# Optimization experiments

Hardware: AMD Instinct MI355X
Metric: run time of the kernel (lower is better)

The kernel has to match this reference:

```python
import math
import jax, jax.numpy as jnp
from jax import lax

D_MODEL = 1024
BATCH = 32
SEQ = 256
DEPTH = 2
DEC_BATCH = 2
DEC_SEQ = 2048

GRID_W = 64
EPS = 1e-6
H_A = 8
DK = 64
DV = 64
W_A = H_A * DV
QKV_W = 2 * H_A * DK + H_A * DV
CONV_K = 3
CHUNK = 64
W_B = 512
HY_ORDER = 2
HY_EMB = 33
HY_HID = 64
HY_DECAY_TARGET = 1e-2
HY_FAST_PCT = 0.3
HY_SLOW_PCT = 1.5
G_C = 8
DC = 64
W_C = G_C * DC
N_BRANCH = 3
D_FF = ((8 * D_MODEL + 3 * 256 - 1) // (3 * 256)) * 256
OFF_Z = QKV_W
OFF_B = OFF_Z + W_A
OFF_A = OFF_B + 2 * H_A
OFF_HY = OFF_A + 2 * H_A
OFF_FN = OFF_HY + (HY_ORDER + 1) * W_B
OFF_GATE = OFF_FN + W_C
D_IN = OFF_GATE + N_BRANCH * D_MODEL


def rmsnorm(x, g):
    xf = x.astype(jnp.float32)
    y = xf * lax.rsqrt(jnp.mean(xf * xf, axis=-1, keepdims=True) + EPS)
    return (y * g.astype(jnp.float32)).astype(x.dtype)


def l2norm(t):
    return t * lax.rsqrt(jnp.sum(t * t, axis=-1, keepdims=True) + EPS)


def centred_dwconv(x, w):
    k = w.shape[0]
    p = k // 2
    L = x.shape[1]
    xp = jnp.pad(x, ((0, 0), (p, p), (0, 0)))
    out = xp[:, 0:L] * w[0]
    for i in range(1, k):
        out = out + xp[:, i:i + L] * w[i]
    return out


def grid_pos_embed(n_tokens):
    rows = n_tokens // GRID_W
    r = jnp.repeat(jnp.arange(rows), GRID_W).astype(jnp.float32)
    col = jnp.tile(jnp.arange(GRID_W), rows).astype(jnp.float32)
    quarter = D_MODEL // 4
    omega = 1.0 / (10000.0 ** (jnp.arange(quarter, dtype=jnp.float32) / quarter))

    def emb(pos):
        a = pos[:, None] * omega[None, :]
        return jnp.concatenate([jnp.sin(a), jnp.cos(a)], axis=-1)

    return jnp.concatenate([emb(r), emb(col)], axis=-1)


def gated_delta_chunked(q, k, v, g, beta, s0):
    bn, L, H, _ = q.shape
    n = L // CHUNK

    def chunks(t):
        t = t.reshape((bn, n, CHUNK, H) + t.shape[3:])
        return jnp.moveaxis(t, 3, 1)

    q, k, v, g, beta = chunks(q), chunks(k), chunks(v), chunks(g), chunks(beta)
    gc = jnp.cumsum(g, axis=-1)
    idx = jnp.arange(CHUNK)
    incl = idx[:, None] >= idx[None, :]
    strict = idx[:, None] > idx[None, :]
    decay = jnp.exp(jnp.where(incl, gc[..., :, None] - gc[..., None, :], -jnp.inf))
    kb = k * beta[..., None]
    a_low = jnp.where(strict, jnp.einsum('bhnid,bhnjd->bhnij', kb, k) * decay, 0.0)
    m = a_low + jnp.eye(CHUNK, dtype=a_low.dtype)
    u = lax.linalg.triangular_solve(m, v * beta[..., None], left_side=True, lower=True, unit_diagonal=True)
    w = lax.linalg.triangular_solve(m, kb * jnp.exp(gc)[..., None], left_side=True, lower=True, unit_diagonal=True)
    qk = jnp.einsum('bhnid,bhnjd->bhnij', q, k) * decay
    qg = q * jnp.exp(gc)[..., None]
    kg = k * jnp.exp(gc[..., -1:] - gc)[..., None]
    glast = jnp.exp(gc[..., -1])

    def step(s, inp):
        u_n, w_n, qk_n, qg_n, kg_n, gl_n = inp
        v_new = u_n - jnp.einsum('bhcd,bhde->bhce', w_n, s)
        o = jnp.einsum('bhcd,bhde->bhce', qg_n, s) + jnp.einsum('bhij,bhje->bhie', qk_n, v_new)
        s = s * gl_n[..., None, None] + jnp.einsum('bhcd,bhce->bhde', kg_n, v_new)
        return s, o

    xs = (jnp.moveaxis(u, 2, 0), jnp.moveaxis(w, 2, 0), jnp.moveaxis(qk, 2, 0),
          jnp.moveaxis(qg, 2, 0), jnp.moveaxis(kg, 2, 0), jnp.moveaxis(glast, 2, 0))
    s_fin, o = lax.scan(step, s0, xs)
    o = jnp.transpose(o, (1, 0, 3, 2, 4)).reshape(bn, L, H, v.shape[-1])
    return o, s_fin


def delta_mixer(qkv_raw, z, b_raw, a_raw, conv_w, a_log, dt_bias, norm_w, s0):
    bn, L, _ = qkv_raw.shape
    f32 = jnp.float32
    qkv = jax.nn.silu(centred_dwconv(qkv_raw, conv_w).astype(f32))
    q = l2norm(qkv[..., :H_A * DK].reshape(bn, L, H_A, DK)) * (DK ** -0.5)
    k = l2norm(qkv[..., H_A * DK:2 * H_A * DK].reshape(bn, L, H_A, DK))
    v = qkv[..., 2 * H_A * DK:].reshape(bn, L, H_A, DV)
    beta = jax.nn.sigmoid(b_raw.astype(f32))
    g = -jnp.exp(a_log.astype(f32)) * jax.nn.softplus(a_raw.astype(f32) + dt_bias.astype(f32))
    flip = lambda t: t[:, ::-1]
    o_f, s_f = gated_delta_chunked(q, k, v, g[:, :, 0], beta[:, :, 0], s0[:, 0])
    o_b, s_b = gated_delta_chunked(flip(q), flip(k), flip(v), flip(g[:, :, 1]), flip(beta[:, :, 1]), s0[:, 1])
    o = o_f + flip(o_b)
    o = rmsnorm(o, norm_w) * jax.nn.silu(z.astype(f32).reshape(bn, L, H_A, DV))
    return o.reshape(bn, L, W_A), jnp.stack([s_f, s_b], axis=1)


def hyena_filters(L, w1, b1, freq, w2, b2, w3):
    f32 = jnp.float32
    bands = (HY_EMB - 1) // 2
    t = jnp.linspace(0.0, 1.0, L, dtype=f32)[:, None]
    wpos = (2.0 * math.pi / L) * jnp.arange(L, dtype=f32)[:, None]
    fr = jnp.linspace(1e-4, bands - 1, bands, dtype=f32)[None, :]
    zpos = jnp.concatenate([t, jnp.cos(fr * wpos), -jnp.sin(fr * wpos)], axis=-1)
    fq = freq.astype(f32)
    h = jnp.sin(fq * (zpos @ w1.astype(f32) + b1.astype(f32)))
    h = jnp.sin(fq * (h @ w2.astype(f32) + b2.astype(f32)))
    h = h @ w3.astype(f32)
    deltas = jnp.abs(jnp.linspace(math.log(HY_DECAY_TARGET) / HY_SLOW_PCT,
                                  math.log(HY_DECAY_TARGET) / HY_FAST_PCT, W_B, dtype=f32))
    window = jnp.exp(-t * deltas[None, :])
    return h.reshape(L, 2 * HY_ORDER, W_B) * window[:, None, :]


def hyena_mixer(xh, conv_w, w1, b1, freq, w2, b2, w3, bias):
    bn, L, _ = xh.shape
    uc = centred_dwconv(xh, conv_w).astype(jnp.float32)
    x1, x2, v = jnp.split(uc, 3, axis=-1)
    hf = hyena_filters(L, w1, b1, freq, w2, b2, w3)
    hspec = jnp.fft.rfft(hf, n=2 * L, axis=0)
    hk = hspec[:, 0::2] + jnp.conj(hspec[:, 1::2])
    bias = bias.astype(jnp.float32)
    z = v
    for o, gate in enumerate((x1, x2)):
        zs = jnp.fft.rfft(z, n=2 * L, axis=1)
        conv = jnp.fft.irfft(zs * hk[None, :, o], n=2 * L, axis=1)[:, :L]
        z = gate * (conv + bias[o] * z)
    return z


def fourier_mixer(xc):
    bn, L, _ = xc.shape
    y = jnp.fft.fft2(xc.astype(jnp.float32).reshape(bn, L, G_C, DC), axes=(1, 3), norm='ortho').real
    return y.reshape(bn, L, W_C)


def parallel_mixer(h, s0, p):
    bn, L, _ = h.shape
    proj = h @ p['w_in']
    y_a, s_fin = delta_mixer(proj[..., :QKV_W], proj[..., OFF_Z:OFF_B],
                             proj[..., OFF_B:OFF_A].reshape(bn, L, 2, H_A),
                             proj[..., OFF_A:OFF_HY].reshape(bn, L, 2, H_A),
                             p['conv_qkv'], p['a_log'], p['dt_bias'], p['norm_a'], s0)
    y_b = hyena_mixer(proj[..., OFF_HY:OFF_FN], p['conv_hy'], p['hy_w1'], p['hy_b1'], p['hy_freq'],
                      p['hy_w2'], p['hy_b2'], p['hy_w3'], p['hy_bias'])
    y_c = fourier_mixer(proj[..., OFF_FN:OFF_GATE])
    gates = jax.nn.sigmoid(proj[..., OFF_GATE:].astype(jnp.float32)).reshape(bn, L, N_BRANCH, D_MODEL)
    merged = (gates[:, :, 0] * (y_a @ p['w_pa']) + gates[:, :, 1] * (y_b @ p['w_pb'])
              + gates[:, :, 2] * (y_c @ p['w_pc']))
    return merged.astype(h.dtype) @ p['w_o'], s_fin


def swiglu(h, w_gu, w_down):
    gu = h @ w_gu
    gate, up = jnp.split(gu, 2, axis=-1)
    return (jax.nn.silu(gate) * up) @ w_down


def trunk_layer(x, mod, s0, p):
    sh1, sc1, g1, sh2, sc2, g2 = jnp.split(mod, 6, axis=-1)
    h = rmsnorm(x, p['norm1_g']) * (1.0 + sc1) + sh1
    y, s_fin = parallel_mixer(h, s0, p)
    x = x + g1 * y
    h = rmsnorm(x, p['norm2_g']) * (1.0 + sc2) + sh2
    x = x + g2 * swiglu(h, p['w_gu'], p['w_down'])
    return x, s_fin


def setup_inputs(seed: int = 0) -> dict:
    key = jax.random.key(seed)
    keys = list(jax.random.split(key, 32))
    f32 = jnp.float32

    def nrm(shape, scale):
        return jax.random.normal(keys.pop(), shape, f32) * scale

    def gain(shape):
        return 1.0 + nrm(shape, 0.02)

    x_prompt = nrm((BATCH, SEQ, D_MODEL), 1.0)
    x_sample = nrm((DEC_BATCH, DEC_SEQ, D_MODEL), 1.0)
    state_delta = nrm((DEC_BATCH, DEPTH, 2, H_A, DK, DV), 0.1)
    c = nrm((DEC_BATCH, D_MODEL), 1.0)
    c_ctx = nrm((D_MODEL,), 1.0)
    w_mod = nrm((DEPTH, D_MODEL, 6 * D_MODEL), 0.5 * D_MODEL ** -0.5)
    b_mod = nrm((DEPTH, 6 * D_MODEL), 0.01)
    norm1_g = gain((DEPTH, D_MODEL))
    norm2_g = gain((DEPTH, D_MODEL))
    w_in = nrm((DEPTH, D_MODEL, D_IN), D_MODEL ** -0.5)
    conv_qkv = nrm((DEPTH, CONV_K, QKV_W), CONV_K ** -0.5)
    a_log = jnp.log(jax.random.uniform(keys.pop(), (DEPTH, 2, H_A), f32, 1.0, 16.0))
    dt = jnp.exp(jax.random.uniform(keys.pop(), (DEPTH, 2, H_A), f32, math.log(1e-3), math.log(1e-1)))
    dt_bias = dt + jnp.log(-jnp.expm1(-dt))
    norm_a = gain((DEPTH, DV))
    conv_hy = nrm((DEPTH, CONV_K, (HY_ORDER + 1) * W_B), CONV_K ** -0.5)
    hy_w1 = nrm((DEPTH, HY_EMB, HY_HID), HY_EMB ** -0.5)
    hy_b1 = nrm((DEPTH, HY_HID), 0.02)
    hy_freq = gain((DEPTH, HY_HID))
    hy_w2 = nrm((DEPTH, HY_HID, HY_HID), HY_HID ** -0.5)
    hy_b2 = nrm((DEPTH, HY_HID), 0.02)
    hy_w3 = nrm((DEPTH, HY_HID, 2 * HY_ORDER * W_B), 0.02)
    hy_bias = nrm((DEPTH, HY_ORDER, W_B), 0.5)
    w_pa = nrm((DEPTH, W_A, D_MODEL), W_A ** -0.5)
    w_pb = nrm((DEPTH, W_B, D_MODEL), W_B ** -0.5)
    w_pc = nrm((DEPTH, W_C, D_MODEL), W_C ** -0.5)
    w_o = nrm((DEPTH, D_MODEL, D_MODEL), D_MODEL ** -0.5)
    w_gu = nrm((DEPTH, D_MODEL, 2 * D_FF), D_MODEL ** -0.5)
    w_down = nrm((DEPTH, D_FF, D_MODEL), D_FF ** -0.5)
    norm_f = gain((D_MODEL,))
    return {"x_prompt": x_prompt, "x_sample": x_sample, "state_delta": state_delta,
            "c": c, "c_ctx": c_ctx, "w_mod": w_mod, "b_mod": b_mod,
            "norm1_g": norm1_g, "norm2_g": norm2_g, "w_in": w_in, "conv_qkv": conv_qkv,
            "a_log": a_log, "dt_bias": dt_bias, "norm_a": norm_a, "conv_hy": conv_hy,
            "hy_w1": hy_w1, "hy_b1": hy_b1, "hy_freq": hy_freq, "hy_w2": hy_w2,
            "hy_b2": hy_b2, "hy_w3": hy_w3, "hy_bias": hy_bias, "w_pa": w_pa,
            "w_pb": w_pb, "w_pc": w_pc, "w_o": w_o, "w_gu": w_gu, "w_down": w_down,
            "norm_f": norm_f}


def reference(x_prompt, x_sample, state_delta, c, c_ctx, w_mod, b_mod, norm1_g, norm2_g,
              w_in, conv_qkv, a_log, dt_bias, norm_a, conv_hy, hy_w1, hy_b1, hy_freq,
# ... rest of the reference not shown
```

## Files before the change

kernel.hip:

```cpp
#include <hip/hip_runtime.h>
#include <cstdio>
#include <cstdint>

#ifndef MK_PER_PHASE
#define MK_PER_PHASE 0
#endif

#ifndef REPMASK
#define REPMASK 0
#endif
#define NREP(k) (((REPMASK >> (k)) & 1) ? 2 : 1)
#define LAS __attribute__((address_space(3)))
#define GAS __attribute__((address_space(1)))
typedef unsigned short bf16_t;
typedef short bf16x8 __attribute__((ext_vector_type(8)));
typedef float f32x4 __attribute__((ext_vector_type(4)));
typedef float f32x2 __attribute__((ext_vector_type(2)));
typedef unsigned u32x4 __attribute__((ext_vector_type(4)));
typedef unsigned u32x2 __attribute__((ext_vector_type(2)));

constexpr int DM = 1024, NTOK = 12288, NCTX = 8192, LCTX = 256, LLAT = 2048, BCTX = 32, BLAT = 2;
constexpr int HA = 8, QKVW = 1536, DFF = 2816, DIN = 7200;
constexpr int OFF_Z = 1536, OFF_B = 2048, OFF_HY = 2080, OFF_FN = 3616, OFF_GATE = 4128;
constexpr float EPS = 1e-6f;
// ... 6 lines not shown
constexpr size_t WS_TABC = 2 * MiB;
constexpr size_t WS_FILC = 3 * MiB;
constexpr size_t WS_FILL = 5 * MiB;
constexpr size_t WS_TABL = 21 * MiB;
constexpr size_t WS_W = 37 * MiB;
constexpr size_t W_N = WS_W;
constexpr size_t W_S = W_N + 2304 * 1024 * 2;
constexpr size_t W_G = W_S + 2560 * 1024 * 2;
constexpr size_t W_P = W_G + 3072 * 1024 * 2;
constexpr size_t W_O3 = W_P + 3 * 1024 * 512 * 2;
constexpr size_t W_GU = W_O3 + 1024 * 3072 * 2;
constexpr size_t W_DN = W_GU + 5632 * 1024 * 2;
constexpr size_t W_END = W_DN + 1024 * 2816 * 2;
static_assert(W_END <= 78 * MiB, "weights region");
constexpr size_t WS_A0 = 78 * MiB;
constexpr size_t WS_QKV = WS_A0, WS_OF = WS_A0, WS_OB = WS_A0 + 12 * MiB;
constexpr size_t WS_Z = 116 * MiB, WS_YA = WS_Z;
constexpr size_t WS_BA = 114 * MiB;
constexpr size_t WS_YB = 128 * MiB, WS_YC = 140 * MiB;
constexpr size_t WS_A5 = 152 * MiB;
constexpr size_t WS_H = WS_A5;
constexpr size_t WS_HYT = WS_A5 + 24 * MiB;
constexpr size_t WS_XCS = WS_A5 + 60 * MiB;
constexpr size_t WS_XCSL = WS_XCS, WS_XCSC = WS_XCS + 8 * MiB;
constexpr size_t WS_QN = WS_A5, WS_KN = WS_A5 + 12 * MiB;
constexpr size_t WS_U = WS_A5 + 24 * MiB;
constexpr size_t WS_WW = WS_A5 + 48 * MiB;
constexpr size_t WS_QK = WS_A5 + 72 * MiB;
constexpr size_t WS_GC = WS_A5 + 96 * MiB;
constexpr size_t WS_GATE = WS_A5 + 24 * MiB;
constexpr size_t WS_ACT = WS_A5 + 24 * MiB;
// ... 267 lines not shown
    static constexpr bool PERM = true;
    bf16_t* O;
    __device__ __forceinline__ void operator()(const Acc& acc, const Unit& u, int wr, int wc, int fr, int fq) const {
#pragma unroll
        for (int ai = 0; ai < 2; ++ai)
#pragma unroll
            for (int m = 0; m < 4; ++m) { const int row = u.r0 + ai * HALF + wr * 64 + m * 16 + fr;
#pragma unroll
                for (int bj = 0; bj < 2; ++bj) { const int col = u.c0 + bj * HALF + wc * 32 + 8 * fq; const f32x4 v0 = acc[ai][bj][m][0], v1 = acc[ai][bj][m][1];
                    bf16_t* p = O + (size_t)row * 3072 + col; const u32x4 gg = *(const u32x4*)p;
                    u32x4 w; w.x = cvt_pk_bf16(v0[0] * bflo(gg.x), v0[1] * bfhi(gg.x)); w.y = cvt_pk_bf16(v0[2] * bflo(gg.y), v0[3] * bfhi(gg.y));
                    w.z = cvt_pk_bf16(v1[0] * bflo(gg.z), v1[1] * bfhi(gg.z)); w.w = cvt_pk_bf16(v1[2] * bflo(gg.w), v1[3] * bfhi(gg.w));
                    *(u32x4*)p = w; } }
    }
};
struct EpiResid {
    static constexpr bool PERM = false;
    float* X; const float* gate;
    __device__ __forceinline__ void operator()(const Acc& acc, const Unit& u, int wr, int wc, int fr, int fq) const {
        const float* gp = gate + (size_t)mod_idx(u.r0) * 6144;
#pragma unroll
        for (int bj = 0; bj < 2; ++bj)
#pragma unroll
            for (int n = 0; n < 2; ++n) { const int col = u.c0 + bj * HALF + wc * 32 + 16 * n + 4 * fq; const f32x4 gv = *(const f32x4*)(gp + col);
#pragma unroll
                for (int ai = 0; ai < 2; ++ai)
#pragma unroll
                    for (int m = 0; m < 4; ++m) { const int row = u.r0 + ai * HALF + wr * 64 + m * 16 + fr; float* p = X + (size_t)row * DM + col;
                        const f32x4 x = *(const f32x4*)p; *(f32x4*)p = x + gv * acc[ai][bj][m][n]; } }
    }
// ... 78 lines not shown

struct Args { const float* in[N_IN]; float* out; unsigned char* ws; int ph_lo, ph_hi, li, pad; };
struct Frame {
    LAS unsigned char* lds; const float* const* in; float* out; unsigned char* ws; unsigned* ctl;
    int tid, lane, wave, G, bid;
};
__device__ __forceinline__ int q_next(Frame& F, int qid) {
    volatile LAS int* slot = (volatile LAS int*)(F.lds + MISC_OFF + 64);
    __syncthreads();
    if (F.tid == 0) *slot = (int)__hip_atomic_fetch_add(F.ctl + CW_Q + 64 * qid, 1u, RLX_AGENT);
    __syncthreads();
    return *slot;
}

__device__ __forceinline__ void transpose_item(const float* W, int ld_src, int col0, bf16_t* WT, int ld_dst, int dst_k0, int row0, int k0, LAS float* scr, int lane) {
#pragma unroll 8
    for (int i = 0; i < 32; ++i) { const int kk = 2 * i + (lane >> 5); scr[kk * 33 + (lane & 31)] = W[(size_t)(k0 + kk) * ld_src + col0 + (lane & 31)]; }
    LDS_WAIT(); asm volatile("" ::: "memory");
    const int c = lane & 7;
#pragma unroll
    for (int j = 0; j < 4; ++j) { const int n = (lane >> 3) + 8 * j; const LAS float* s = scr + (8 * c) * 33 + n;
        u32x4 o; o.x = pk2(s[0 * 33], s[1 * 33]); o.y = pk2(s[2 * 33], s[3 * 33]); o.z = pk2(s[4 * 33], s[5 * 33]); o.w = pk2(s[6 * 33], s[7 * 33]);
        *(u32x4*)(WT + (size_t)(row0 + n) * ld_dst + dst_k0 + k0 + 8 * c) = o; }
    LDS_WAIT(); asm volatile("" ::: "memory");
}
__device__ __forceinline__ void prep_weights(Frame& F, int l) {
    LAS float* scr = (LAS float*)(F.lds + F.wave * 16384);
    const int gw = F.bid * NWAVES + F.wave, NGW = F.G * NWAVES;
    const float* w_in = F.in[I_WIN] + (size_t)l * DM * DIN;
    unsigned char* ws = F.ws;
    constexpr int NI_QKVZBA = 16 * (2080 / 32), NI_HY = 16 * 48, NI_G = 16 * 96, NI_P = 8 * 32, NI_O = 16 * 32, NI_GU = 16 * 176, NI_DN = 44 * 32;
    constexpr int NITEMS = NI_QKVZBA + NI_HY + NI_G + 3 * NI_P + 3 * NI_O + NI_GU + NI_DN;
// ... 31 lines not shown
#pragma unroll 4
                for (int cp = 0; cp < 64; ++cp) { const float w = tile[kk * 65 + cp]; const int idx = (c * cp) & 63; ac += w * ctab[idx]; as += w * ctab[64 + idx]; }
                bf16_t* d = (bf16_t*)(ws + W_S);
                d[(size_t)(1536 + g * 64 + c) * 1024 + kb * 64 + kk] = (bf16_t)f2bf(ac);
                d[(size_t)(2048 + g * 64 + c) * 1024 + kb * 64 + kk] = (bf16_t)f2bf(as); }
        }
        __syncthreads();
    }
}
__device__ __forceinline__ void prep_filters(Frame& F, int l) {
    LAS float* zp = (LAS float*)F.lds;
    LAS float* h1 = zp + 64 * 33;
    LAS float* h2 = h1 + 64 * 64;
    const float* w1 = F.in[I_HW1] + l * 33 * 64; const float* b1 = F.in[I_HB1] + l * 64; const float* fq = F.in[I_HFREQ] + l * 64;
    const float* w2 = F.in[I_HW2] + l * 64 * 64; const float* b2 = F.in[I_HB2] + l * 64; const float* w3 = F.in[I_HW3] + (size_t)l * 64 * 2048;
    for (int task = F.G - 1 - F.bid; task < 36; task += F.G) {
        const int L = task < 32 ? LLAT : LCTX, t0 = (task < 32 ? task : task - 32) * 64;
        float* fil = (float*)(F.ws + (task < 32 ? WS_FILL : WS_FILC));
        __syncthreads();
        for (int i = F.tid; i < 64 * 33; i += NTHR) { const int tt = i / 33, e = i % 33; const int ti = t0 + tt;
            float v;
            if (e == 0) v = (float)ti / (float)(L - 1);
            else { const int b = (e - 1) & 15; const float fr = 1e-4f + (15.0f - 1e-4f) * (float)b / 15.0f; const float rv = fr * ((float)ti / (float)L);
                   v = e <= 16 ? cos_rev(rv) : -sin_rev(rv); }
            zp[i] = v; }
        __syncthreads();
        for (int i = F.tid; i < 4096; i += NTHR) { const int tt = i >> 6, j = i & 63; float a = b1[j];
            for (int e = 0; e < 33; ++e) a += zp[tt * 33 + e] * w1[e * 64 + j];
            h1[i] = sin_rad(fq[j] * a); }
        __syncthreads();
        for (int i = F.tid; i < 4096; i += NTHR) { const int tt = i >> 6, j = i & 63; float a = b2[j];
            for (int k = 0; k < 64; ++k) a += h1[tt * 64 + k] * w2[k * 64 + j];
            h2[i] = sin_rad(fq[j] * a); }
        __syncthreads();
        for (int q = 0; q < 4; ++q) { const int n = F.tid + 512 * q, c = n & 511;
            float wc[64];
#pragma unroll
            for (int k = 0; k < 64; ++k) wc[k] = w3[(size_t)k * 2048 + n];
            const float dmin = 4.605170185988091f / 1.5f, dmax = 4.605170185988091f / 0.3f;
            const float delta = dmin + (dmax - dmin) * (float)c / 511.0f;
            float* dst = fil + (size_t)n * L + t0;
#pragma unroll 1
            for (int tt = 0; tt < 64; ++tt) { float a = 0.f;
#pragma unroll
                for (int k = 0; k < 64; ++k) a += h2[tt * 64 + k] * wc[k];
                const float tl = (float)(t0 + tt) / (float)(L - 1); dst[tt] = a * expf(-tl * delta); } }
    }
    __syncthreads();
}
__device__ __forceinline__ void prep_mod(Frame& F) {
    LAS float* sc = (LAS float*)F.lds;
    LAS float* red = sc + 3 * 1024;
    __syncthreads();
    for (int i = F.tid; i < 3 * 1024; i += NTHR) { const int mi = i >> 10, k = i & 1023; const float v = mi == 0 ? F.in[I_CCTX][k] : F.in[I_C][(mi - 1) * 1024 + k]; sc[i] = v / (1.f + expf(-v)); }
    __syncthreads();
    float* mod = (float*)(F.ws + WS_MOD);
    for (int task = F.bid; task < 192; task += F.G) {
        const int l = task / 96, j = task % 96, n = j * 64 + F.lane;
        const float* w = F.in[I_WMOD] + (size_t)l * 1024 * 6144 + n;
        float a0 = 0.f, a1 = 0.f, a2 = 0.f;
        const int kb = F.wave * 128;
#pragma unroll 8
        for (int k = 0; k < 128; ++k) { const float wv = w[(size_t)(kb + k) * 6144]; a0 += sc[kb + k] * wv; a1 += sc[1024 + kb + k] * wv; a2 += sc[2048 + kb + k] * wv; }
        red[(F.wave * 3 + 0) * 64 + F.lane] = a0; red[(F.wave * 3 + 1) * 64 + F.lane] = a1; red[(F.wave * 3 + 2) * 64 + F.lane] = a2;
        __syncthreads();
        if (F.tid < 192) { const int mi = F.tid >> 6, ln = F.tid & 63; float s = F.in[I_BMOD][l * 6144 + j * 64 + ln];
            for (int w8 = 0; w8 < 8; ++w8) s += red[(w8 * 3 + mi) * 64 + ln];
            mod[((size_t)l * 3 + mi) * 6144 + j * 64 + ln] = s; }
        __syncthreads();
    }
}
__device__ __forceinline__ void prep_x_tables(Frame& F) {
    const int gt = F.bid * NTHR + F.tid, NG = F.G * NTHR;
    for (int i = gt; i < NTOK * DM / 4; i += NG) {
        const int row = i >> 8, c4 = (i & 255) * 4;
        f32x4 v;
        if (row < NCTX) v = *(const f32x4*)(F.in[I_XP] + (size_t)row * DM + c4);
// ... 125 lines not shown
                const float gv[4] = {bflo(gx.x), bfhi(gx.x), bflo(gx.y), bfhi(gx.y)}, zv[4] = {bflo(zz.x), bfhi(zz.x), bflo(zz.y), bfhi(zz.y)};
                float y[4];
#pragma unroll
                for (int e = 0; e < 4; ++e) y[e] = gv[e] * (acc[4 * g + e] + (o == 0 ? bias0 : bias1) * zv[e]);
                if (o == 0) *(LAS u32x2*)(lds + HY_ZP2 + zo) = (u32x2){pk2(y[0], y[1]), pk2(y[2], y[3])};
                else {
#pragma unroll
                    for (int e = 0; e < 4; ++e) yb[(size_t)(row0 + p + e) * 512 + c] = (bf16_t)f2bf(y[e]); } }
        }
        __syncthreads();
    }
}

__device__ __forceinline__ int kpos32(int k) { return (k & ~31) | (((k >> 2) & 3) << 3) | (((k >> 4) & 1) << 2) | (k & 3); }
__device__ __forceinline__ size_t chunk_lin(int s, int n) { return (size_t)(s < 32 ? s * 4 + n : 128 + (s - 32) * 32 + n); }
__device__ __forceinline__ void d1_task(Frame& F, int l, int s, int h, int n) {
    LAS bf16_t* qb = (LAS bf16_t*)F.lds;
    LAS bf16_t* kb = qb + 64 * 72;
    LAS float* kf = (LAS float*)(kb + 64 * 72);
    LAS float* vf = kf + 4096;
    LAS float* ATf = vf + 4096;
    LAS float* ATb = ATf + 4096;
    LAS float* sm = ATb + 4096;
    LAS float* betaf = sm, *betab = sm + 64, *gcf = sm + 128, *gcb = sm + 192;
    int tid_ = F.tid; asm volatile("" : "+v"(tid_));
    const int tid = tid_, lane = tid & 63, wave = __builtin_amdgcn_readfirstlane(tid >> 6);
    const int L = seq_len(s), row0 = seq_start(s) + n * 64, tpos0 = n * 64;
    const bf16_t* qkv = (const bf16_t*)(F.ws + WS_QKV);
    const float* cw = F.in[I_CONVQKV] + (size_t)l * 3 * QKVW;
    const size_t cl = chunk_lin(s, n);
    __syncthreads();
    {
        const int t = tid >> 3, sub = tid & 7, tp = tpos0 + t;
        const float m0 = tp > 0 ? 1.f : 0.f, m2 = tp < L - 1 ? 1.f : 0.f;
#pragma unroll
        for (int part = 0; part < 3; ++part) {
            const int ch = part * 512 + h * 64 + sub * 8;
            const bf16_t* src = qkv + (size_t)(row0 + t) * QKVW + ch;
            const u32x4 r1 = *(const u32x4*)src, r0 = *(const u32x4*)(tp > 0 ? src - QKVW : src), r2 = *(const u32x4*)(tp < L - 1 ? src + QKVW : src);
            const f32x4 w0a = *(const f32x4*)(cw + ch), w0b = *(const f32x4*)(cw + ch + 4), w1a = *(const f32x4*)(cw + QKVW + ch), w1b = *(const f32x4*)(cw + QKVW + ch + 4),
                        w2a = *(const f32x4*)(cw + 2 * QKVW + ch), w2b = *(const f32x4*)(cw + 2 * QKVW + ch + 4);
            const unsigned a0[4] = {r0.x, r0.y, r0.z, r0.w}, a1[4] = {r1.x, r1.y, r1.z, r1.w}, a2[4] = {r2.x, r2.y, r2.z, r2.w};
            const float w0[8] = {w0a[0], w0a[1], w0a[2], w0a[3], w0b[0], w0b[1], w0b[2], w0b[3]}, w1[8] = {w1a[0], w1a[1], w1a[2], w1a[3], w1b[0], w1b[1], w1b[2], w1b[3]},
                        w2[8] = {w2a[0], w2a[1], w2a[2], w2a[3], w2b[0], w2b[1], w2b[2], w2b[3]};
            float v[8]; float ss = 0.f;
#pragma unroll
            for (int e = 0; e < 8; ++e) { const float x0 = (e & 1) ? bfhi(a0[e >> 1]) : bflo(a0[e >> 1]), x1 = (e & 1) ? bfhi(a1[e >> 1]) : bflo(a1[e >> 1]), x2 = (e & 1) ? bfhi(a2[e >> 1]) : bflo(a2[e >> 1]);
                float a = x1 * w1[e] + m0 * x0 * w0[e] + m2 * x2 * w2[e]; a = a / (1.f + __expf(-a)); v[e] = a; ss += a * a; }
            if (part < 2) { ss += __shfl_xor(ss, 1); ss += __shfl_xor(ss, 2); ss += __shfl_xor(ss, 4);
                const float rs = (part == 0 ? 0.125f : 1.0f) / sqrtf(ss + EPS);
#pragma unroll
                for (int e = 0; e < 8; ++e) v[e] *= rs; }
            if (part == 2) { *(LAS f32x4*)(vf + t * 64 + sub * 8) = (f32x4){v[0], v[1], v[2], v[3]}; *(LAS f32x4*)(vf + t * 64 + sub * 8 + 4) = (f32x4){v[4], v[5], v[6], v[7]}; }
            else { const u32x4 pk = (u32x4){pk2(v[0], v[1]), pk2(v[2], v[3]), pk2(v[4], v[5]), pk2(v[6], v[7])};
                *(LAS u32x4*)((part == 0 ? qb : kb) + t * 72 + sub * 8) = pk;
                if (part == 0) { bf16_t* qo = (bf16_t*)(F.ws + WS_QN) + (size_t)(row0 + t) * 512 + h * 64;
                    *(u32x2*)(qo + kpos32(sub * 8)) = (u32x2){pk.x, pk.y}; *(u32x2*)(qo + kpos32(sub * 8 + 4)) = (u32x2){pk.z, pk.w}; }
                else { *(LAS f32x4*)(kf + t * 64 + sub * 8) = (f32x4){v[0], v[1], v[2], v[3]}; *(LAS f32x4*)(kf + t * 64 + sub * 8 + 4) = (f32x4){v[4], v[5], v[6], v[7]}; } }
        }
    }
    if (wave < 2) { const int dir = wave, t = lane; const float* ba = (const float*)(F.ws + WS_BA) + (size_t)(row0 + t) * 32;
        const float braw = ba[dir * 8 + h], araw = ba[16 + dir * 8 + h];
        const float al = F.in[I_ALOG][l * 16 + dir * 8 + h], dtb = F.in[I_DTB][l * 16 + dir * 8 + h];
        const float xx = araw + dtb; const float sp = xx > 20.f ? xx : log1pf(expf(xx));
        float a = -expf(al) * sp;
#pragma unroll
        for (int o = 1; o < 64; o <<= 1) { const float y = dir == 0 ? __shfl_up(a, o) : __shfl_down(a, o); if (dir == 0 ? (lane >= o) : (lane + o < 64)) a += y; }
        (dir == 0 ? betaf : betab)[t] = 1.f / (1.f + expf(-braw)); (dir == 0 ? gcf : gcb)[t] = a;
        ((float*)(F.ws + WS_GC))[((size_t)(dir * 8 + h) * 192 + cl) * 64 + t] = a; }
    __syncthreads();
    {
        const int prod = wave >> 2, ti = (wave >> 1) & 1, tj = wave & 1, r = lane & 31, hh = lane >> 5;
        const LAS bf16_t* Am = kb + (32 * ti + r) * 72 + 8 * hh; const LAS bf16_t* Bm = (prod == 0 ? kb : qb) + (32 * tj + r) * 72 + 8 * hh;
        f32x16 acc;
#pragma unroll
        for (int e = 0; e < 16; ++e) acc[e] = 0.f;
#pragma unroll
        for (int ks = 0; ks < 4; ++ks) acc = __builtin_amdgcn_mfma_f32_32x32x16_bf16(*(const LAS bf16x8*)(Am + 16 * ks), *(const LAS bf16x8*)(Bm + 16 * ks), acc, 0, 0, 0);
        const int col = 32 * tj + r;
        const size_t offF = ((size_t)(0 * 8 + h) * 192 + cl) * 4096, offB = ((size_t)(1 * 8 + h) * 192 + cl) * 4096;
        if (prod == 0) {
            const int j = col; const float gfj = gcf[j], gbj = gcb[j];
#pragma unroll
            for (int g = 0; g < 4; ++g) { const int i4 = 32 * ti + 8 * g + 4 * hh; float ff[4], fb[4];
#pragma unroll
                for (int e = 0; e < 4; ++e) { const int i = i4 + e; const float v = acc[4 * g + e];
                    ff[e] = i > j ? betaf[i] * v * __expf(gcf[i] - gfj) : 0.f; fb[e] = i < j ? betab[i] * v * __expf(gcb[i] - gbj) : 0.f; }
                *(LAS f32x4*)(ATf + j * 64 + i4) = (f32x4){ff[0], ff[1], ff[2], ff[3]};
                *(LAS f32x4*)(ATb + (63 - j) * 64 + (60 - i4)) = (f32x4){fb[3], fb[2], fb[1], fb[0]}; }
        } else {
            const int i = col; const float gfi = gcf[i], gbi = gcb[i]; bf16_t* QKo = (bf16_t*)(F.ws + WS_QK);
#pragma unroll
            for (int g = 0; g < 4; ++g) { const int j4 = 32 * ti + 8 * g + 4 * hh; float ff[4], fb[4];
#pragma unroll
                for (int e = 0; e < 4; ++e) { const int j = j4 + e; const float v = acc[4 * g + e];
                    ff[e] = i >= j ? v * __expf(gfi - gcf[j]) : 0.f; fb[e] = i <= j ? v * __expf(gbi - gcb[j]) : 0.f; }
                const int pj = kpos32(j4);
                *(u32x2*)(QKo + offF + (size_t)i * 64 + pj) = (u32x2){pk2(ff[0], ff[1]), pk2(ff[2], ff[3])};
                *(u32x2*)(QKo + offB + (size_t)i * 64 + pj) = (u32x2){pk2(fb[0], fb[1]), pk2(fb[2], fb[3])}; }
        }
    }
    __syncthreads();
    const size_t offF = ((size_t)(0 * 8 + h) * 192 + cl) * 4096, offB = ((size_t)(1 * 8 + h) * 192 + cl) * 4096;
    if (wave >= 4) {
        const int t2 = tid - 256, d = t2 >> 2, cg = t2 & 3; bf16_t* kt = (bf16_t*)(F.ws + WS_KN) + ((size_t)h * 192 + cl) * 4096 + d * 64;
#pragma unroll
        for (int g = 0; g < 4; ++g) { const int c = 16 * cg + 4 * g;
            const unsigned w0 = (unsigned)kb[(c + 0) * 72 + d] | ((unsigned)kb[(c + 1) * 72 + d] << 16), w1 = (unsigned)kb[(c + 2) * 72 + d] | ((unsigned)kb[(c + 3) * 72 + d] << 16);
            *(u32x2*)(kt + kpos32(c)) = (u32x2){w0, w1}; }
    } else {
        const int c = lane;
        int dmask = (wave >> 1) * 63, isw = wave & 1;
        asm volatile("" : "+v"(dmask), "+v"(isw));
        const bool bdir = dmask != 0, bw = isw != 0;
        const LAS float* AT = ATf + (bdir ? 4096 : 0);
        const LAS float* bet = betaf + (bdir ? 64 : 0); const LAS float* gcc = gcf + (bdir ? 64 : 0);
        const LAS float* srcm = (bw ? kf : vf) + c;
        float x[64];
#pragma unroll
        for (int p = 0; p < 64; ++p) { const int t = p ^ dmask; const float be = bet[t]; const float eg = __expf(gcc[t]);
            x[p] = srcm[t * 64] * (bw ? be * eg : be); }
#pragma unroll
        for (int j = 0; j < 63; ++j) { const float xj = x[j];
#pragma unroll
            for (int i = j + 1; i < 64; ++i) x[i] -= AT[j * 64 + i] * xj;
            if ((j & 3) == 3) __builtin_amdgcn_sched_barrier(0); }
        __builtin_amdgcn_sched_barrier(0);
        int dmask2 = dmask; asm volatile("" : "+v"(dmask2));
        const size_t offD = bdir ? offB : offF;
        if (!bw) {
            bf16_t* dst = (bf16_t*)(F.ws + WS_U) + offD + (size_t)c * 64;
#pragma unroll
            for (int g = 0; g < 8; ++g) { unsigned w[4];
#pragma unroll
                for (int k = 0; k < 4; ++k) { const float a = x[8 * g + 2 * k], b = x[8 * g + 2 * k + 1]; w[k] = pk2(bdir ? b : a, bdir ? a : b); }
                const u32x4 o = bdir ? (u32x4){w[3], w[2], w[1], w[0]} : (u32x4){w[0], w[1], w[2], w[3]};
                *(u32x4*)(dst + (bdir ? 56 - 8 * g : 8 * g)) = o; }
        } else {
            bf16_t* dst = (bf16_t*)(F.ws + WS_WW) + offD + kpos32(c);
#pragma unroll
            for (int p = 0; p < 64; ++p) dst[(p ^ dmask2) * 64] = (bf16_t)f2bf(-x[p]);
// ... 129 lines not shown
        if (IN(pb + 2)) {
            for (int rep = 0; rep < NREP(12); ++rep) { PHASE_FRAME(); Gemm g{4096, 8192, 8192}; SchedFourL S{(const char*)(ws + WS_TABL), (const char*)(ws + WS_XCSL), P.bid};
              EpiScaleBf16 E{(bf16_t*)(ws + WS_YC), 512, 1.0f / sqrtf(64.0f * 2048.0f)};
              gemm_phase<EpiScaleBf16, SchedFourL, true, true>(ring, g, S, E); }
            { PHASE_FRAME(); Gemm g{512, 1024, 1024}; SchedFourC S{(const char*)(ws + WS_TABC), (const char*)(ws + WS_XCSC), P.bid - 32};
              EpiScaleBf16 E{(bf16_t*)(ws + WS_YC), 512, 1.0f / sqrtf(64.0f * 256.0f)};
              gemm_phase<EpiScaleBf16, SchedFourC, true, true>(ring, g, S, E); }
            for (int rep = 0; rep < NREP(2); ++rep) { PHASE_FRAME(); __syncthreads();
              for (int t = q_next(P, 2 * l + 0 + 4 * rep); t < 1536; t = q_next(P, 2 * l + 0 + 4 * rep)) {
                if (t < 512) hyena_task(P, l, t, 0);
                else { const int tt = t - 512; hyena_task(P, l, tt >> 1, 1 + (tt & 1)); }
              } }
        }
        SEAM(pb + 2);
        if (IN(pb + 3)) for (int rep = 0; rep < NREP(3); ++rep) { PHASE_FRAME();
            for (int t = P.bid; t < 1536; t += P.G) {
                int s, h, n;
                if (t < 1024) { s = t >> 5; h = (t >> 2) & 7; n = t & 3; } else { const int tt = t - 1024; s = 32 + (tt >> 8); h = (tt >> 5) & 7; n = tt & 31; }
                d1_task(P, l, s, h, n);
            }
        }
        SEAM(pb + 3);
        if (IN(pb + 4)) for (int rep = 0; rep < NREP(4); ++rep) { PHASE_FRAME();
            const int gw = P.wave * P.G + P.bid, NW = NWAVES * P.G;
            if (gw < 128) { d2_wave_task(P, l, 32 + (gw >> 6), (gw >> 3) & 7, (gw >> 2) & 1, gw & 3); }
            else for (int tt = gw - 128; tt < 2048; tt += NW - 128) d2_wave_task(P, l, tt >> 6, (tt >> 3) & 7, (tt >> 2) & 1, tt & 3);
        }
        SEAM(pb + 4);
        if (IN(pb + 5)) { PHASE_FRAME(); phase_combine(P, l); phase_norm(P, P.in[I_N1G] + l * DM, MODL, 0, 1024, (bf16_t*)(ws + WS_H)); }
        SEAM(pb + 5);
        if (IN(pb + 6)) for (int rep = 0; rep < NREP(6); ++rep) { PHASE_FRAME(); Gemm g{1024, 2048, 2048}; Sched2D S{(const char*)(ws + WS_H), (const char*)(ws + W_G), (size_t)256 * 2048, (size_t)256 * 2048, 48, 12, P.G, P.bid, 0, 0};
            EpiGate E{(bf16_t*)(ws + WS_GATE)};
            gemm_phase<EpiGate, Sched2D, true, true>(ring, g, S, E); }
        SEAM(pb + 6);
        if (IN(pb + 7)) { PHASE_FRAME(); Gemm g{512, 1024, 1024};
            static_assert(WS_YB == WS_YA + 12 * MiB && WS_YC == WS_YB + 12 * MiB, "y buffers 12 MiB apart");
            SchedMerge S{(const char*)(ws + WS_YA), (const char*)(ws + W_P), P.G, P.bid};
            EpiMerge E{(bf16_t*)(ws + WS_GATE)};
            gemm_phase<EpiMerge, SchedMerge, true, true>(ring, g, S, E); }
        SEAM(pb + 7);
        if (IN(pb + 8)) { PHASE_FRAME(); Gemm g{3072, 6144, 6144}; Sched2D S{(const char*)(ws + WS_GATE), (const char*)(ws + W_O3), (size_t)256 * 6144, (size_t)256 * 6144, 48, 4, P.G, P.bid, 0, 0};
            EpiResid E{P.out, MODL + 2048};
            gemm_phase<EpiResid, Sched2D, false, true>(ring, g, S, E); }
        SEAM(pb + 8);
        if (IN(pb + 9)) { PHASE_FRAME(); phase_norm(P, P.in[I_N2G] + l * DM, MODL, 3072, 4096, (bf16_t*)(ws + WS_H)); }
        SEAM(pb + 9);
        if (IN(pb + 10)) for (int rep = 0; rep < NREP(10); ++rep) { PHASE_FRAME(); Gemm g{1024, 2048, 2048}; Sched2D S{(const char*)(ws + WS_H), (const char*)(ws + W_GU), (size_t)256 * 2048, (size_t)256 * 2048, 48, 22, P.G, P.bid, 0, 0};
            EpiGU E{(bf16_t*)(ws + WS_ACT)};
            gemm_phase<EpiGU, Sched2D, true, true>(ring, g, S, E); }
        SEAM(pb + 10);
        if (IN(pb + 11)) { PHASE_FRAME(); Gemm g{DFF, DFF * 2, DFF * 2}; Sched2D S{(const char*)(ws + WS_ACT), (const char*)(ws + W_DN), (size_t)256 * DFF * 2, (size_t)256 * DFF * 2, 48, 4, P.G, P.bid, 0, 0};
            EpiResid E{P.out, MODL + 5120};
            gemm_phase<EpiResid, Sched2D, false, true>(ring, g, S, E); }
        SEAM(pb + 11);
    }
    if (IN(25)) { PHASE_FRAME(); phase_final(P); }
// ... 27 lines not shown
```

Before: 2.680 ms.

## Pre-sum gated branch outputs before W_O, split d1 across half-blocks, tweak prep loops

The merge phase now runs three per-branch projections that accumulate gated outputs into a single 1024-wide bf16 buffer. The output GEMM then shrinks from K=3072 to K=1024, which removes two thirds of its MACs. The d1 DeltaNet chunk task now runs two chunks per block, one per half-block of four waves, with v stored as bf16 and the triangular solve reading A rows through readlane broadcasts instead of LDS loads. Smaller changes batch the transpose loads into registers, split hyena filter tasks four ways and unroll the modulation loop further. The risks are extra bf16 rounding in the accumulated merge, three serialized merge passes, and more register pressure in the solve.

```diff
diff --git a/kernel.hip b/kernel.hip
--- a/kernel.hip
+++ b/kernel.hip
@@ -44,7 +44,7 @@
 constexpr size_t W_END = W_DN + 1024 * 2816 * 2;
 static_assert(W_END <= 78 * MiB, "weights region");
 constexpr size_t WS_A0 = 78 * MiB;
-constexpr size_t WS_QKV = WS_A0, WS_OF = WS_A0, WS_OB = WS_A0 + 12 * MiB;
+constexpr size_t WS_QKV = WS_A0, WS_OF = WS_A0, WS_OB = WS_A0 + 12 * MiB, WS_MRG = WS_A0;
 constexpr size_t WS_Z = 116 * MiB, WS_YA = WS_Z;
 constexpr size_t WS_BA = 114 * MiB;
 constexpr size_t WS_YB = 128 * MiB, WS_YC = 140 * MiB;
@@ -342,6 +342,23 @@
                     *(u32x4*)p = w; } }
     }
 };
+struct EpiMergeAcc {
+    static constexpr bool PERM = true;
+    bf16_t* M; const bf16_t* G; int gcol0; int first;
+    __device__ __forceinline__ void operator()(const Acc& acc, const Unit& u, int wr, int wc, int fr, int fq) const {
+#pragma unroll
+        for (int ai = 0; ai < 2; ++ai)
+#pragma unroll
+            for (int m = 0; m < 4; ++m) { const int row = u.r0 + ai * HALF + wr * 64 + m * 16 + fr;
+#pragma unroll
+                for (int bj = 0; bj < 2; ++bj) { const int col = u.c0 + bj * HALF + wc * 32 + 8 * fq; const f32x4 v0 = acc[ai][bj][m][0], v1 = acc[ai][bj][m][1];
+                    const u32x4 gg = *(const u32x4*)(G + (size_t)row * 3072 + gcol0 + col); bf16_t* p = M + (size_t)row * 1024 + col;
+                    float o[8] = {v0[0] * bflo(gg.x), v0[1] * bfhi(gg.x), v0[2] * bflo(gg.y), v0[3] * bfhi(gg.y), v1[0] * bflo(gg.z), v1[1] * bfhi(gg.z), v1[2] * bflo(gg.w), v1[3] * bfhi(gg.w)};
+                    if (!first) { const u32x4 mm = *(const u32x4*)p; o[0] += bflo(mm.x); o[1] += bfhi(mm.x); o[2] += bflo(mm.y); o[3] += bfhi(mm.y); o[4] += bflo(mm.z); o[5] += bfhi(mm.z); o[6] += bflo(mm.w); o[7] += bfhi(mm.w); }
+                    u32x4 w; w.x = cvt_pk_bf16(o[0], o[1]); w.y = cvt_pk_bf16(o[2], o[3]); w.z = cvt_pk_bf16(o[4], o[5]); w.w = cvt_pk_bf16(o[6], o[7]);
+                    *(u32x4*)p = w; } }
+    }
+};
 struct EpiResid {
     static constexpr bool PERM = false;
     float* X; const float* gate;
@@ -450,8 +467,11 @@
 }
 
 __device__ __forceinline__ void transpose_item(const float* W, int ld_src, int col0, bf16_t* WT, int ld_dst, int dst_k0, int row0, int k0, LAS float* scr, int lane) {
-#pragma unroll 8
-    for (int i = 0; i < 32; ++i) { const int kk = 2 * i + (lane >> 5); scr[kk * 33 + (lane & 31)] = W[(size_t)(k0 + kk) * ld_src + col0 + (lane & 31)]; }
+    float tv[32];
+#pragma unroll
+    for (int i = 0; i < 32; ++i) tv[i] = W[(size_t)(k0 + 2 * i + (lane >> 5)) * ld_src + col0 + (lane & 31)];
+#pragma unroll
+    for (int i = 0; i < 32; ++i) scr[(2 * i + (lane >> 5)) * 33 + (lane & 31)] = tv[i];
     LDS_WAIT(); asm volatile("" ::: "memory");
     const int c = lane & 7;
 #pragma unroll
@@ -513,7 +533,8 @@
     LAS float* h2 = h1 + 64 * 64;
     const float* w1 = F.in[I_HW1] + l * 33 * 64; const float* b1 = F.in[I_HB1] + l * 64; const float* fq = F.in[I_HFREQ] + l * 64;
     const float* w2 = F.in[I_HW2] + l * 64 * 64; const float* b2 = F.in[I_HB2] + l * 64; const float* w3 = F.in[I_HW3] + (size_t)l * 64 * 2048;
-    for (int task = F.G - 1 - F.bid; task < 36; task += F.G) {
+    for (int task4 = F.G - 1 - F.bid; task4 < 144; task4 += F.G) {
+        const int task = task4 >> 2, qsel = task4 & 3;
         const int L = task < 32 ? LLAT : LCTX, t0 = (task < 32 ? task : task - 32) * 64;
         float* fil = (float*)(F.ws + (task < 32 ? WS_FILL : WS_FILC));
         __syncthreads();
@@ -532,7 +553,7 @@
             for (int k = 0; k < 64; ++k) a += h1[tt * 64 + k] * w2[k * 64 + j];
             h2[i] = sin_rad(fq[j] * a); }
         __syncthreads();
-        for (int q = 0; q < 4; ++q) { const int n = F.tid + 512 * q, c = n & 511;
+        { const int n = F.tid + 512 * qsel, c = n & 511;
             float wc[64];
 #pragma unroll
             for (int k = 0; k < 64; ++k) wc[k] = w3[(size_t)k * 2048 + n];
@@ -559,7 +580,7 @@
         const float* w = F.in[I_WMOD] + (size_t)l * 1024 * 6144 + n;
         float a0 = 0.f, a1 = 0.f, a2 = 0.f;
         const int kb = F.wave * 128;
-#pragma unroll 8
+#pragma unroll 32
         for (int k = 0; k < 128; ++k) { const float wv = w[(size_t)(kb + k) * 6144]; a0 += sc[kb + k] * wv; a1 += sc[1024 + kb + k] * wv; a2 += sc[2048 + kb + k] * wv; }
         red[(F.wave * 3 + 0) * 64 + F.lane] = a0; red[(F.wave * 3 + 1) * 64 + F.lane] = a1; red[(F.wave * 3 + 2) * 64 + F.lane] = a2;
         __syncthreads();
@@ -715,24 +736,29 @@
 
 __device__ __forceinline__ int kpos32(int k) { return (k & ~31) | (((k >> 2) & 3) << 3) | (((k >> 4) & 1) << 2) | (k & 3); }
 __device__ __forceinline__ size_t chunk_lin(int s, int n) { return (size_t)(s < 32 ? s * 4 + n : 128 + (s - 32) * 32 + n); }
+constexpr int D1_GRP_BYTES = 61440;
 __device__ __forceinline__ void d1_task(Frame& F, int l, int s, int h, int n) {
-    LAS bf16_t* qb = (LAS bf16_t*)F.lds;
+    int tid_ = F.tid; asm volatile("" : "+v"(tid_));
+    const int tid = tid_, lane = tid & 63, wave = __builtin_amdgcn_readfirstlane(tid >> 6), lw = wave & 3, lt = tid & 255;
+    LAS unsigned char* base = F.lds + (wave >> 2) * D1_GRP_BYTES;
+    LAS bf16_t* qb = (LAS bf16_t*)base;
     LAS bf16_t* kb = qb + 64 * 72;
-    LAS float* kf = (LAS float*)(kb + 64 * 72);
-    LAS float* vf = kf + 4096;
-    LAS float* ATf = vf + 4096;
+    LAS bf16_t* vb = kb + 64 * 72;
+    LAS float* ATf = (LAS float*)(vb + 64 * 72);
     LAS float* ATb = ATf + 4096;
     LAS float* sm = ATb + 4096;
     LAS float* betaf = sm, *betab = sm + 64, *gcf = sm + 128, *gcb = sm + 192;
-    int tid_ = F.tid; asm volatile("" : "+v"(tid_));
-    const int tid = tid_, lane = tid & 63, wave = __builtin_amdgcn_readfirstlane(tid >> 6);
     const int L = seq_len(s), row0 = seq_start(s) + n * 64, tpos0 = n * 64;
     const bf16_t* qkv = (const bf16_t*)(F.ws + WS_QKV);
     const float* cw = F.in[I_CONVQKV] + (size_t)l * 3 * QKVW;
     const size_t cl = chunk_lin(s, n);
-    __syncthreads();
-    {
-        const int t = tid >> 3, sub = tid & 7, tp = tpos0 + t;
+    float braw = 0.f, araw = 0.f, al = 0.f, dtb = 0.f;
+    if (lw < 2) { const float* ba = (const float*)(F.ws + WS_BA) + (size_t)(row0 + lane) * 32; braw = ba[lw * 8 + h]; araw = ba[16 + lw * 8 + h];
+        al = F.in[I_ALOG][l * 16 + lw * 8 + h]; dtb = F.in[I_DTB][l * 16 + lw * 8 + h]; }
+    __syncthreads();
+#pragma unroll 1
+    for (int th2 = 0; th2 < 2 * NREP(14); ++th2) { const int th = th2 & 1;
+        const int t = (lt >> 3) + 32 * th, sub = lt & 7, tp = tpos0 + t;
         const float m0 = tp > 0 ? 1.f : 0.f, m2 = tp < L - 1 ? 1.f : 0.f;
 #pragma unroll
         for (int part = 0; part < 3; ++part) {
@@ -752,17 +778,13 @@
                 const float rs = (part == 0 ? 0.125f : 1.0f) / sqrtf(ss + EPS);
 #pragma unroll
                 for (int e = 0; e < 8; ++e) v[e] *= rs; }
-            if (part == 2) { *(LAS f32x4*)(vf + t * 64 + sub * 8) = (f32x4){v[0], v[1], v[2], v[3]}; *(LAS f32x4*)(vf + t * 64 + sub * 8 + 4) = (f32x4){v[4], v[5], v[6], v[7]}; }
-            else { const u32x4 pk = (u32x4){pk2(v[0], v[1]), pk2(v[2], v[3]), pk2(v[4], v[5]), pk2(v[6], v[7])};
-                *(LAS u32x4*)((part == 0 ? qb : kb) + t * 72 + sub * 8) = pk;
-                if (part == 0) { bf16_t* qo = (bf16_t*)(F.ws + WS_QN) + (size_t)(row0 + t) * 512 + h * 64;
-                    *(u32x2*)(qo + kpos32(sub * 8)) = (u32x2){pk.x, pk.y}; *(u32x2*)(qo + kpos32(sub * 8 + 4)) = (u32x2){pk.z, pk.w}; }
-                else { *(LAS f32x4*)(kf + t * 64 + sub * 8) = (f32x4){v[0], v[1], v[2], v[3]}; *(LAS f32x4*)(kf + t * 64 + sub * 8 + 4) = (f32x4){v[4], v[5], v[6], v[7]}; } }
-        }
-    }
-    if (wave < 2) { const int dir = wave, t = lane; const float* ba = (const float*)(F.ws + WS_BA) + (size_t)(row0 + t) * 32;
-        const float braw = ba[dir * 8 + h], araw = ba[16 + dir * 8 + h];
-        const float al = F.in[I_ALOG][l * 16 + dir * 8 + h], dtb = F.in[I_DTB][l * 16 + dir * 8 + h];
+            const u32x4 pk = (u32x4){pk2(v[0], v[1]), pk2(v[2], v[3]), pk2(v[4], v[5]), pk2(v[6], v[7])};
+            *(LAS u32x4*)((part == 0 ? qb : (part == 1 ? kb : vb)) + t * 72 + sub * 8) = pk;
+            if (part == 0) { bf16_t* qo = (bf16_t*)(F.ws + WS_QN) + (size_t)(row0 + t) * 512 + h * 64;
+                *(u32x2*)(qo + kpos32(sub * 8)) = (u32x2){pk.x, pk.y}; *(u32x2*)(qo + kpos32(sub * 8 + 4)) = (u32x2){pk.z, pk.w}; }
+        }
+    }
+    if (lw < 2) { const int dir = lw, t = lane;
         const float xx = araw + dtb; const float sp = xx > 20.f ? xx : log1pf(expf(xx));
         float a = -expf(al) * sp;
 #pragma unroll
@@ -770,62 +792,64 @@
         (dir == 0 ? betaf : betab)[t] = 1.f / (1.f + expf(-braw)); (dir == 0 ? gcf : gcb)[t] = a;
         ((float*)(F.ws + WS_GC))[((size_t)(dir * 8 + h) * 192 + cl) * 64 + t] = a; }
     __syncthreads();
+    const size_t offF = ((size_t)(0 * 8 + h) * 192 + cl) * 4096, offB = ((size_t)(1 * 8 + h) * 192 + cl) * 4096;
     {
-        const int prod = wave >> 2, ti = (wave >> 1) & 1, tj = wave & 1, r = lane & 31, hh = lane >> 5;
-        const LAS bf16_t* Am = kb + (32 * ti + r) * 72 + 8 * hh; const LAS bf16_t* Bm = (prod == 0 ? kb : qb) + (32 * tj + r) * 72 + 8 * hh;
-        f32x16 acc;
-#pragma unroll
-        for (int e = 0; e < 16; ++e) acc[e] = 0.f;
-#pragma unroll
-        for (int ks = 0; ks < 4; ++ks) acc = __builtin_amdgcn_mfma_f32_32x32x16_bf16(*(const LAS bf16x8*)(Am + 16 * ks), *(const LAS bf16x8*)(Bm + 16 * ks), acc, 0, 0, 0);
-        const int col = 32 * tj + r;
-        const size_t offF = ((size_t)(0 * 8 + h) * 192 + cl) * 4096, offB = ((size_t)(1 * 8 + h) * 192 + cl) * 4096;
-        if (prod == 0) {
-            const int j = col; const float gfj = gcf[j], gbj = gcb[j];
-#pragma unroll
-            for (int g = 0; g < 4; ++g) { const int i4 = 32 * ti + 8 * g + 4 * hh; float ff[4], fb[4];
-#pragma unroll
-                for (int e = 0; e < 4; ++e) { const int i = i4 + e; const float v = acc[4 * g + e];
-                    ff[e] = i > j ? betaf[i] * v * __expf(gcf[i] - gfj) : 0.f; fb[e] = i < j ? betab[i] * v * __expf(gcb[i] - gbj) : 0.f; }
-                *(LAS f32x4*)(ATf + j * 64 + i4) = (f32x4){ff[0], ff[1], ff[2], ff[3]};
-                *(LAS f32x4*)(ATb + (63 - j) * 64 + (60 - i4)) = (f32x4){fb[3], fb[2], fb[1], fb[0]}; }
-        } else {
-            const int i = col; const float gfi = gcf[i], gbi = gcb[i]; bf16_t* QKo = (bf16_t*)(F.ws + WS_QK);
-#pragma unroll
-            for (int g = 0; g < 4; ++g) { const int j4 = 32 * ti + 8 * g + 4 * hh; float ff[4], fb[4];
-#pragma unroll
-                for (int e = 0; e < 4; ++e) { const int j = j4 + e; const float v = acc[4 * g + e];
-                    ff[e] = i >= j ? v * __expf(gfi - gcf[j]) : 0.f; fb[e] = i <= j ? v * __expf(gbi - gcb[j]) : 0.f; }
-                const int pj = kpos32(j4);
-                *(u32x2*)(QKo + offF + (size_t)i * 64 + pj) = (u32x2){pk2(ff[0], ff[1]), pk2(ff[2], ff[3])};
-                *(u32x2*)(QKo + offB + (size_t)i * 64 + pj) = (u32x2){pk2(fb[0], fb[1]), pk2(fb[2], fb[3])}; }
-        }
-    }
-    __syncthreads();
-    const size_t offF = ((size_t)(0 * 8 + h) * 192 + cl) * 4096, offB = ((size_t)(1 * 8 + h) * 192 + cl) * 4096;
-    if (wave >= 4) {
-        const int t2 = tid - 256, d = t2 >> 2, cg = t2 & 3; bf16_t* kt = (bf16_t*)(F.ws + WS_KN) + ((size_t)h * 192 + cl) * 4096 + d * 64;
-#pragma unroll
-        for (int g = 0; g < 4; ++g) { const int c = 16 * cg + 4 * g;
-            const unsigned w0 = (unsigned)kb[(c + 0) * 72 + d] | ((unsigned)kb[(c + 1) * 72 + d] << 16), w1 = (unsigned)kb[(c + 2) * 72 + d] | ((unsigned)kb[(c + 3) * 72 + d] << 16);
-            *(u32x2*)(kt + kpos32(c)) = (u32x2){w0, w1}; }
-    } else {
+        const int ti = lw >> 1, tj = lw & 1, r = lane & 31, hh = lane >> 5, col = 32 * tj + r;
+#pragma unroll 1
+        for (int prod2 = 0; prod2 < 2 * NREP(15); ++prod2) { const int prod = prod2 & 1;
+            const LAS bf16_t* Am = kb + (32 * ti + r) * 72 + 8 * hh; const LAS bf16_t* Bm = (prod == 0 ? kb : qb) + (32 * tj + r) * 72 + 8 * hh;
+            f32x16 acc;
+#pragma unroll
+            for (int e = 0; e < 16; ++e) acc[e] = 0.f;
+#pragma unroll
+            for (int ks = 0; ks < 4; ++ks) acc = __builtin_amdgcn_mfma_f32_32x32x16_bf16(*(const LAS bf16x8*)(Am + 16 * ks), *(const LAS bf16x8*)(Bm + 16 * ks), acc, 0, 0, 0);
+            if (prod == 0) {
+                const int j = col; const float gfj = gcf[j], gbj = gcb[j];
+#pragma unroll
+                for (int g = 0; g < 4; ++g) { const int i4 = 32 * ti + 8 * g + 4 * hh; float ff[4], fb[4];
+#pragma unroll
+                    for (int e = 0; e < 4; ++e) { const int i = i4 + e; const float v = acc[4 * g + e];
+                        ff[e] = i > j ? betaf[i] * v * __expf(gcf[i] - gfj) : 0.f; fb[e] = i < j ? betab[i] * v * __expf(gcb[i] - gbj) : 0.f; }
+                    *(LAS f32x4*)(ATf + j * 64 + i4) = (f32x4){ff[0], ff[1], ff[2], ff[3]};
+                    *(LAS f32x4*)(ATb + (63 - j) * 64 + (60 - i4)) = (f32x4){fb[3], fb[2], fb[1], fb[0]}; }
+            } else {
+                const int i = col; const float gfi = gcf[i], gbi = gcb[i]; bf16_t* QKo = (bf16_t*)(F.ws + WS_QK);
+#pragma unroll
+                for (int g = 0; g < 4; ++g) { const int j4 = 32 * ti + 8 * g + 4 * hh; float ff[4], fb[4];
+#pragma unroll
+                    for (int e = 0; e < 4; ++e) { const int j = j4 + e; const float v = acc[4 * g + e];
+                        ff[e] = i >= j ? v * __expf(gfi - gcf[j]) : 0.f; fb[e] = i <= j ? v * __expf(gbi - gcb[j]) : 0.f; }
+                    const int pj = kpos32(j4);
+                    *(u32x2*)(QKo + offF + (size_t)i * 64 + pj) = (u32x2){pk2(ff[0], ff[1]), pk2(ff[2], ff[3])};
+                    *(u32x2*)(QKo + offB + (size_t)i * 64 + pj) = (u32x2){pk2(fb[0], fb[1]), pk2(fb[2], fb[3])}; }
+            }
+        }
+    }
+    { const int d = lt >> 2, cg = lt & 3; bf16_t* kt = (bf16_t*)(F.ws + WS_KN) + ((size_t)h * 192 + cl) * 4096 + d * 64;
+#pragma unroll
+      for (int g = 0; g < 4; ++g) { const int c = 16 * cg + 4 * g;
+          const unsigned w0 = (unsigned)kb[(c + 0) * 72 + d] | ((unsigned)kb[(c + 1) * 72 + d] << 16), w1 = (unsigned)kb[(c + 2) * 72 + d] | ((unsigned)kb[(c + 3) * 72 + d] << 16);
+          *(u32x2*)(kt + kpos32(c)) = (u32x2){w0, w1}; } }
+    __syncthreads();
+#pragma unroll 1
+    for (int srep = 0; srep < NREP(16); ++srep) {
         const int c = lane;
-        int dmask = (wave >> 1) * 63, isw = wave & 1;
+        int dmask = (lw >> 1) * 63, isw = lw & 1;
         asm volatile("" : "+v"(dmask), "+v"(isw));
         const bool bdir = dmask != 0, bw = isw != 0;
-        const LAS float* AT = ATf + (bdir ? 4096 : 0);
+        const LAS float* AT = ATf + (bdir ? 4096 : 0) + c;
         const LAS float* bet = betaf + (bdir ? 64 : 0); const LAS float* gcc = gcf + (bdir ? 64 : 0);
-        const LAS float* srcm = (bw ? kf : vf) + c;
+        const LAS bf16_t* srcm = (bw ? kb : vb) + c;
         float x[64];
 #pragma unroll
         for (int p = 0; p < 64; ++p) { const int t = p ^ dmask; const float be = bet[t]; const float eg = __expf(gcc[t]);
-            x[p] = srcm[t * 64] * (bw ? be * eg : be); }
-#pragma unroll
-        for (int j = 0; j < 63; ++j) { const float xj = x[j];
-#pragma unroll
-            for (int i = j + 1; i < 64; ++i) x[i] -= AT[j * 64 + i] * xj;
-            if ((j & 3) == 3) __builtin_amdgcn_sched_barrier(0); }
+            x[p] = bf2f(srcm[t * 72]) * (bw ? be * eg : be); }
+        float arow = AT[0];
+#pragma unroll
+        for (int j = 0; j < 63; ++j) { const float anext = AT[(j < 62 ? j + 1 : j) * 64]; const float xj = x[j];
+#pragma unroll
+            for (int i = j + 1; i < 64; ++i) { const float a = __builtin_bit_cast(float, __builtin_amdgcn_readlane(__builtin_bit_cast(int, arow), i)); x[i] -= a * xj; }
+            arow = anext; }
         __builtin_amdgcn_sched_barrier(0);
         int dmask2 = dmask; asm volatile("" : "+v"(dmask2));
         const size_t offD = bdir ? offB : offF;
@@ -985,7 +1009,7 @@
         }
         SEAM(pb + 2);
         if (IN(pb + 3)) for (int rep = 0; rep < NREP(3); ++rep) { PHASE_FRAME();
-            for (int t = P.bid; t < 1536; t += P.G) {
+            for (int t0 = 2 * P.bid; t0 < 1536; t0 += 2 * P.G) { const int t = t0 + (P.wave >> 2);
                 int s, h, n;
                 if (t < 1024) { s = t >> 5; h = (t >> 2) & 7; n = t & 3; } else { const int tt = t - 1024; s = 32 + (tt >> 8); h = (tt >> 5) & 7; n = tt & 31; }
                 d1_task(P, l, s, h, n);
@@ -1004,13 +1028,16 @@
             EpiGate E{(bf16_t*)(ws + WS_GATE)};
             gemm_phase<EpiGate, Sched2D, true, true>(ring, g, S, E); }
         SEAM(pb + 6);
-        if (IN(pb + 7)) { PHASE_FRAME(); Gemm g{512, 1024, 1024};
+        if (IN(pb + 7)) {
             static_assert(WS_YB == WS_YA + 12 * MiB && WS_YC == WS_YB + 12 * MiB, "y buffers 12 MiB apart");
-            SchedMerge S{(const char*)(ws + WS_YA), (const char*)(ws + W_P), P.G, P.bid};
-            EpiMerge E{(bf16_t*)(ws + WS_GATE)};
-            gemm_phase<EpiMerge, SchedMerge, true, true>(ring, g, S, E); }
+#pragma unroll 1
+            for (int br = 0; br < 3; ++br) { PHASE_FRAME(); Gemm g{512, 1024, 1024};
+                Sched2D S{(const char*)(ws + WS_YA + (size_t)br * 12 * MiB), (const char*)(ws + W_P + (size_t)br * MiB), (size_t)256 * 1024, (size_t)256 * 1024, 48, 4, P.G, P.bid, 0, 0};
+                EpiMergeAcc E{(bf16_t*)(ws + WS_MRG), (const bf16_t*)(ws + WS_GATE), br * 1024, br == 0 ? 1 : 0};
+                gemm_phase<EpiMergeAcc, Sched2D, true, true>(ring, g, S, E); }
+        }
         SEAM(pb + 7);
-        if (IN(pb + 8)) { PHASE_FRAME(); Gemm g{3072, 6144, 6144}; Sched2D S{(const char*)(ws + WS_GATE), (const char*)(ws + W_O3), (size_t)256 * 6144, (size_t)256 * 6144, 48, 4, P.G, P.bid, 0, 0};
+        if (IN(pb + 8)) { PHASE_FRAME(); Gemm g{1024, 2048, 6144}; Sched2D S{(const char*)(ws + WS_MRG), (const char*)(ws + W_O3), (size_t)256 * 2048, (size_t)256 * 6144, 48, 4, P.G, P.bid, 0, 0};
             EpiResid E{P.out, MODL + 2048};
             gemm_phase<EpiResid, Sched2D, false, true>(ring, g, S, E); }
         SEAM(pb + 8);
```

New measurement: 2.298 ms. 1.17x faster.
